# Kernel tuning notes

Hardware: AMD Instinct MI355X
Metric: run time of the kernel (lower is better)

The kernel has to match this reference:

```python
import math
import jax
import jax.numpy as jnp
from jax import lax
import numpy as np

D_MODEL = 1024
BATCH = 16
SEQ = 4096
DEPTH = 4

HEAD_DIM = 64
GRID_W = 64
EPS = 1e-6
NEG_INF = -1e30

NA_HEADS = 4
NA_KH_MAX = 8
NA_KW = 16

DIL_HEADS = 8
DIL_PATTERNS = ((128, 1), (512, 4), (2048, 16))
DIL_BLK = 128

MLA_HEADS = 4
MLA_Q_LORA = 384
MLA_KV_LORA = 256
MLA_NOPE = 64
MLA_ROPE = 32
MLA_V = 64
MLA_BLK = 128
ROPE_THETA = 10000.0

T5_BUCKETS = 32
T5_MAX_DIST = 1024

D_FF = 2816
CONV_W = 3

D_A = NA_HEADS * HEAD_DIM
D_B = DIL_HEADS * HEAD_DIM
D_C = MLA_HEADS * MLA_V
D_MIX = D_A + D_B + D_C
D_IN = 3 * D_A + 3 * D_B + MLA_Q_LORA + MLA_KV_LORA + MLA_ROPE
N_MOD = 6


def rms_norm(x, g):
    xf = x.astype(jnp.float32)
    y = xf * lax.rsqrt(jnp.mean(xf * xf, axis=-1, keepdims=True) + EPS)
    return (y * g.astype(jnp.float32)).astype(x.dtype)


def rope_tables(seq_len):
    inv_freq = jnp.asarray(ROPE_THETA ** (-np.arange(0, MLA_ROPE, 2, dtype=np.float32) / MLA_ROPE), jnp.float32)
    ang = jnp.arange(seq_len, dtype=jnp.float32)[:, None] * inv_freq[None, :]
    return jnp.cos(ang), jnp.sin(ang)


def apply_rope(x, cos, sin):
    half = x.shape[-1] // 2
    x1, x2 = x[..., :half], x[..., half:]
    c = cos[None, :, None, :].astype(x.dtype)
    s = sin[None, :, None, :].astype(x.dtype)
    return jnp.concatenate([x1 * c - x2 * s, x1 * s + x2 * c], axis=-1)


def neighbourhood_attention(q, k, v, rpb):
    B, S, H, Dh = q.shape
    rows = S // GRID_W
    kh = min(NA_KH_MAX, rows)
    qg = q.reshape(B, rows, GRID_W, H, Dh)
    kg = k.reshape(B, rows, GRID_W, H, Dh)
    vg = v.reshape(B, rows, GRID_W, H, Dh)
    col = np.arange(GRID_W)
    c_start = np.clip(col - NA_KW // 2, 0, GRID_W - NA_KW)
    c_idx = c_start[:, None] + np.arange(NA_KW)[None, :]
    d_col = c_idx - col[:, None] + (NA_KW - 1)
    row = np.arange(rows)
    r_start = np.clip(row - kh // 2, 0, rows - kh)
    d_row = r_start[:, None] + np.arange(kh)[None, :] - row[:, None] + (NA_KH_MAX - 1)
    scale = Dh ** -0.5

    def one_row(args):
        r, r0, dr = args
        q_r = lax.dynamic_index_in_dim(qg, r, axis=1, keepdims=False)
        k_r = lax.dynamic_slice_in_dim(kg, r0, kh, axis=1)[:, :, c_idx]
        v_r = lax.dynamic_slice_in_dim(vg, r0, kh, axis=1)[:, :, c_idx]
        bias = rpb[:, dr[:, None, None], d_col[None, :, :]]
        s = jnp.einsum("bwhd,biwjhd->bhwij", q_r, k_r).astype(jnp.float32) * scale
        s = s + jnp.transpose(bias, (0, 2, 1, 3)).astype(jnp.float32)[None]
        p = jax.nn.softmax(s.reshape(B, H, GRID_W, kh * NA_KW), axis=-1)
        p = p.reshape(B, H, GRID_W, kh, NA_KW).astype(v.dtype)
        return jnp.einsum("bhwij,biwjhd->bwhd", p, v_r)

    out = lax.map(one_row, (jnp.arange(rows, dtype=jnp.int32),
                            jnp.asarray(r_start, jnp.int32),
                            jnp.asarray(d_row, jnp.int32)))
    return jnp.transpose(out, (1, 0, 2, 3, 4)).reshape(B, S, H, Dh)


def t5_bucket(rel):
    nb = T5_BUCKETS // 2
    max_exact = nb // 2
    n = np.abs(rel)
    large = max_exact + (np.log(np.maximum(n, 1) / max_exact)
                         / math.log(T5_MAX_DIST / max_exact) * (nb - max_exact)).astype(np.int64)
    large = np.minimum(large, nb - 1)
    return (np.where(rel > 0, nb, 0) + np.where(n < max_exact, n, large)).astype(np.int32)


def dilated_branch(q, k, v, t5_table, window, dilation):
    B, S, H, Dh = q.shape
    d = dilation
    half = window // (2 * d)
    L = S // d
    nblk = -(-L // DIL_BLK)
    Lp = nblk * DIL_BLK
    kb_len = DIL_BLK + 2 * half

    def residue_major(t):
        return jnp.transpose(t.reshape(B, L, d, H, Dh), (0, 2, 1, 3, 4))

    qr = jnp.pad(residue_major(q), ((0, 0), (0, 0), (0, Lp - L), (0, 0), (0, 0)))
    qr = qr.reshape(B, d, nblk, DIL_BLK, H, Dh)
    kv_pad = ((0, 0), (0, 0), (half, Lp - L + half), (0, 0), (0, 0))
    k_idx = np.arange(nblk)[:, None] * DIL_BLK + np.arange(kb_len)[None, :]
    kr = jnp.take(jnp.pad(residue_major(k), kv_pad), k_idx, axis=2)
    vr = jnp.take(jnp.pad(residue_major(v), kv_pad), k_idx, axis=2)

    a = np.arange(DIL_BLK)[:, None]
    j = np.arange(kb_len)[None, :]
    rel_m = j - half - a
    m_key = np.arange(nblk)[:, None, None] * DIL_BLK + (j - half)[None]
    valid = (np.abs(rel_m) <= half)[None] & (m_key >= 0) & (m_key < L)
    bias = jnp.transpose(t5_table[t5_bucket(rel_m * d)], (2, 0, 1)).astype(jnp.float32)

    s = jnp.einsum("brnqhd,brnkhd->brnhqk", qr, kr).astype(jnp.float32) * (Dh ** -0.5)
    s = jnp.where(valid[None, None, :, None], s + bias, NEG_INF)
    lse = jax.nn.logsumexp(s, axis=-1)
    p = jnp.exp(s - lse[..., None]).astype(v.dtype)
    o = jnp.einsum("brnhqk,brnkhd->brnqhd", p, vr)
    o = o.reshape(B, d, Lp, H, Dh)[:, :, :L]
    o = jnp.transpose(o, (0, 2, 1, 3, 4)).reshape(B, S, H, Dh)
    lse = jnp.transpose(lse, (0, 1, 2, 4, 3)).reshape(B, d, Lp, H)[:, :, :L]
    lse = jnp.transpose(lse, (0, 2, 1, 3)).reshape(B, S, H)
    return o, lse


def dilated_attention(q, k, v, t5_table):
    outs, lses = [], []
    for window, dilation in DIL_PATTERNS:
        o, lse = dilated_branch(q, k, v, t5_table, window, dilation)
        outs.append(o)
        lses.append(lse)
    w = jax.nn.softmax(jnp.stack(lses, axis=0), axis=0)
    mixed = jnp.sum(w[..., None] * jnp.stack(outs, axis=0).astype(jnp.float32), axis=0)
    return mixed.astype(q.dtype)


def latent_attention(c_q, c_kv, k_rope_raw, g_q, g_kv, w_uq, w_ukv, cos, sin):
    B, S, _ = c_q.shape
    q = (rms_norm(c_q, g_q) @ w_uq).reshape(B, S, MLA_HEADS, MLA_NOPE + MLA_ROPE)
    q_nope, q_rope = q[..., :MLA_NOPE], apply_rope(q[..., MLA_NOPE:], cos, sin)
    kv = (rms_norm(c_kv, g_kv) @ w_ukv).reshape(B, S, MLA_HEADS, MLA_NOPE + MLA_V)
    k_nope, v = kv[..., :MLA_NOPE], kv[..., MLA_NOPE:]
    k_rope = apply_rope(k_rope_raw[:, :, None, :], cos, sin)[:, :, 0]
    nb = S // MLA_BLK
    scale = (MLA_NOPE + MLA_ROPE) ** -0.5

    def to_blocks(t):
        return jnp.moveaxis(t.reshape(B, nb, MLA_BLK, MLA_HEADS, t.shape[-1]), 1, 0)

    def one_block(args):
        qn, qr = args
        s = jnp.einsum("bqhd,bkhd->bhqk", qn, k_nope) + jnp.einsum("bqhd,bkd->bhqk", qr, k_rope)
        p = jax.nn.softmax(s.astype(jnp.float32) * scale, axis=-1).astype(v.dtype)
        return jnp.einsum("bhqk,bkhd->bqhd", p, v)

    o = lax.map(one_block, (to_blocks(q_nope), to_blocks(q_rope)))
    return jnp.moveaxis(o, 0, 1).reshape(B, S, MLA_HEADS * MLA_V)


def hybrid_mixer(h, w_in, rpb, t5_table, g_q, g_kv, w_uq, w_ukv, w_out, cos, sin):
    B, S, _ = h.shape
    z = h @ w_in
    bounds = [int(b) for b in np.cumsum([D_A, D_A, D_A, D_B, D_B, D_B, MLA_Q_LORA, MLA_KV_LORA])]
    q_a, k_a, v_a, q_b, k_b, v_b, c_q, c_kv, k_rope_raw = jnp.split(z, bounds, axis=-1)

    def heads(t, n):
        return t.reshape(B, S, n, HEAD_DIM)

    o_a = neighbourhood_attention(heads(q_a, NA_HEADS), heads(k_a, NA_HEADS),
                                  heads(v_a, NA_HEADS), rpb).reshape(B, S, D_A)
    o_b = dilated_attention(heads(q_b, DIL_HEADS), heads(k_b, DIL_HEADS),
                            heads(v_b, DIL_HEADS), t5_table).reshape(B, S, D_B)
    o_c = latent_attention(c_q, c_kv, k_rope_raw, g_q, g_kv, w_uq, w_ukv, cos, sin)
    return jnp.concatenate([o_a, o_b, o_c], axis=-1) @ w_out


def conv_ffn(h, w_up, conv_w, conv_b, w_down):
    S = h.shape[1]
    a, g = jnp.split(h @ w_up, 2, axis=-1)
    pad = CONV_W // 2
    gp = jnp.pad(g, ((0, 0), (pad, pad), (0, 0)))
    gc = conv_b
    for i in range(CONV_W):
        gc = gc + gp[:, i:i + S] * conv_w[i]
    return (jax.nn.gelu(gc) * a) @ w_down


def setup_inputs(seed: int = 0) -> dict:
    key = jax.random.key(seed)
    ks = jax.random.split(key, 20)

    def nrm(k, shape, s):
        return jax.random.normal(k, shape, jnp.float32) * s

    def gain(k, shape):
        return 1.0 + 0.05 * jax.random.normal(k, shape, jnp.float32)

    return {
        "x": nrm(ks[0], (BATCH, SEQ, D_MODEL), 1.0),
        "c": nrm(ks[1], (BATCH, D_MODEL), 1.0),
        "w_ada": nrm(ks[2], (DEPTH, D_MODEL, N_MOD * D_MODEL), 0.5 * D_MODEL ** -0.5),
        "b_ada": nrm(ks[3], (DEPTH, N_MOD * D_MODEL), 0.02),
        "g_pre_mix": gain(ks[4], (DEPTH, D_MODEL)),
        "g_post_mix": gain(ks[5], (DEPTH, D_MODEL)),
        "g_pre_ffn": gain(ks[6], (DEPTH, D_MODEL)),
        "g_post_ffn": gain(ks[7], (DEPTH, D_MODEL)),
        "w_in": nrm(ks[8], (DEPTH, D_MODEL, D_IN), D_MODEL ** -0.5),
        "na_rpb": nrm(ks[9], (DEPTH, NA_HEADS, 2 * NA_KH_MAX - 1, 2 * NA_KW - 1), 0.1),
        "t5_table": nrm(ks[10], (T5_BUCKETS, DIL_HEADS), 0.1),
        "mla_g_q": gain(ks[11], (DEPTH, MLA_Q_LORA)),
        "mla_g_kv": gain(ks[12], (DEPTH, MLA_KV_LORA)),
        "w_uq": nrm(ks[13], (DEPTH, MLA_Q_LORA, MLA_HEADS * (MLA_NOPE + MLA_ROPE)), MLA_Q_LORA ** -0.5),
        "w_ukv": nrm(ks[14], (DEPTH, MLA_KV_LORA, MLA_HEADS * (MLA_NOPE + MLA_V)), MLA_KV_LORA ** -0.5),
        "w_out": nrm(ks[15], (DEPTH, D_MIX, D_MODEL), D_MIX ** -0.5),
        "w_up": nrm(ks[16], (DEPTH, D_MODEL, 2 * D_FF), D_MODEL ** -0.5),
        "conv_w": nrm(ks[17], (DEPTH, CONV_W, D_FF), CONV_W ** -0.5),
        "conv_b": nrm(ks[18], (DEPTH, D_FF), 0.02),
        "w_down": nrm(ks[19], (DEPTH, D_FF, D_MODEL), D_FF ** -0.5),
    }


def reference(x, c, w_ada, b_ada, g_pre_mix, g_post_mix, g_pre_ffn, g_post_ffn, w_in, na_rpb,
              t5_table, mla_g_q, mla_g_kv, w_uq, w_ukv, w_out, w_up, conv_w, conv_b, w_down):
    S = x.shape[1]
    cos, sin = rope_tables(S)
    c_act = jax.nn.silu(c)
    for l in range(DEPTH):
        mod = c_act @ w_ada[l] + b_ada[l]
        sh1, sc1, g1, sh2, sc2, g2 = [m[:, None, :] for m in jnp.split(mod, N_MOD, axis=-1)]
        h = rms_norm(x, g_pre_mix[l]) * (1.0 + sc1) + sh1
        y = hybrid_mixer(h, w_in[l], na_rpb[l], t5_table, mla_g_q[l], mla_g_kv[l],
                         w_uq[l], w_ukv[l], w_out[l], cos, sin)
        x = x + g1 * rms_norm(y, g_post_mix[l])
        h = rms_norm(x, g_pre_ffn[l]) * (1.0 + sc2) + sh2
        y = conv_ffn(h, w_up[l], conv_w[l], conv_b[l], w_down[l])
        x = x + g2 * rms_norm(y, g_post_ffn[l])
    return x
```

## Files before the change

### kernel.hip

```cpp
#include <hip/hip_runtime.h>
#include <hip/hip_cooperative_groups.h>
#include <cstdint>
#include <cstdio>
namespace cg = cooperative_groups;

#define LAS __attribute__((address_space(3)))
typedef unsigned short bf16_t;
typedef short bf16x8 __attribute__((ext_vector_type(8)));
typedef short s16x4 __attribute__((ext_vector_type(4)));
typedef float f32x4 __attribute__((ext_vector_type(4)));
typedef float f32x2 __attribute__((ext_vector_type(2)));
typedef unsigned u32x4 __attribute__((ext_vector_type(4)));
typedef unsigned u32x2 __attribute__((ext_vector_type(2)));
typedef __bf16 bf16x2_t __attribute__((ext_vector_type(2)));

constexpr int DM = 1024, NB = 16, SEQ = 4096, MTOK = NB * SEQ, DEPTH = 4;
constexpr int DIN = 2976, ZLD = 3072, DFF = 2816;
constexpr int ZC_QA = 0, ZC_KA = 256, ZC_VA = 512, ZC_QB = 768, ZC_KB = 1280, ZC_VB = 1792, ZC_CQ = 2304, ZC_CKV = 2688, ZC_KR = 2944;
constexpr float EPS = 1e-6f, LOG2E = 1.4426950408889634f;
constexpr int NTHR = 512, NWAVE = 8;
constexpr int S64 = 160, S96 = 224;

constexpr size_t MiB = 1u << 20;
constexpr size_t WS_MOD = 0;
// ... 587 lines not shown
                unsigned char* wl = ws + WS_W + (size_t)l * WL_STRIDE;
                if (r < PZ_IN) *(u32x4*)(wl + WL_IN + (size_t)DIN * DM * 2 + (size_t)r * 16) = z4;
                else *(u32x4*)(wl + WL_UQ + (size_t)384 * 384 * 2 + (size_t)(r - PZ_IN) * 16) = z4;
            }
        }
        for (int it = bid * NTHR + tid; it < SEQ * 16; it += G * NTHR) {
            const int s = it >> 4, i = it & 15;
            const float invf = powf(10000.0f, -(float)(2 * i) / 32.0f);
            const float ang = (float)s * invf;
            const double t = (double)ang * 0.15915494309189535;
            const float fr = (float)(t - floor(t));
            cosT[it] = __builtin_amdgcn_cosf(fr); sinT[it] = __builtin_amdgcn_sinf(fr);
        }
        for (int it = bid * NTHR + tid; it < 3 * 8 * 129; it += G * NTHR) {
            const int p = it / (8 * 129), h = (it / 129) % 8, idx = it % 129, rel = idx - 64, n = rel < 0 ? -rel : rel;
            const int bk = (int)T5B[p][n] + (rel > 0 ? 16 : 0);
            lutg[(p * 8 + h) * 132 + idx] = P.in[I_T5][bk * 8 + h] * LOG2E;
        }
        __syncthreads();
        for (int pair = bid; pair < 96; pair += G) {
            const int l = pair / 24, nc = pair % 24, ks = wave;
#pragma unroll 4
            for (int e = lane; e < 2048; e += 64) { const int b = e >> 7, k = e & 127; const float cv = P.in[I_C][b * DM + ks * 128 + k]; scr[e] = cv / (1.0f + __expf(-cv)); }
            asm volatile("s_waitcnt lgkmcnt(0)" ::: "memory");
            f32x4 accm[16];
#pragma unroll
            for (int b = 0; b < 16; ++b) accm[b] = (f32x4){0.f, 0.f, 0.f, 0.f};
            const float* wp = P.in[I_WADA] + ((size_t)l * DM + ks * 128) * 6144 + nc * 256 + 4 * lane;
#pragma unroll 4
            for (int k = 0; k < 128; ++k) {
                const f32x4 w = *(const f32x4*)(wp + (size_t)k * 6144);
#pragma unroll
                for (int b = 0; b < 16; ++b) accm[b] = accm[b] + w * scr[b * 128 + k];
            }
            asm volatile("s_waitcnt lgkmcnt(0)" ::: "memory");
#pragma unroll
            for (int b = 0; b < 16; ++b) *(LAS f32x4*)(scr + b * 256 + 4 * lane) = accm[b];
            __syncthreads();
            const LAS float* part = (const LAS float*)lds;
#pragma unroll
            for (int j = 0; j < 8; ++j) {
                const int o = tid + NTHR * j, b = o >> 8, n = o & 255;
                float sum = P.in[I_BADA][l * 6144 + nc * 256 + n];
#pragma unroll
                for (int w = 0; w < 8; ++w) sum += part[w * 4096 + o];
                modp[((size_t)l * 16 + b) * 6144 + nc * 256 + n] = sum;
            }
            __syncthreads();
        }
    }
    GSYNC();
    { LOCAL_IDS
    for (int row = gw; row < MTOK; row += 4 * NGW)
        rowwise_rows<4>(row, NGW, P.in[I_X], nullptr, nullptr, 0, modp, nullptr, P.in[I_GPREMIX], 1024, 0, XN, lane);
    }
    GSYNC();

    for (int l = 0; l < DEPTH; ++l) {
        unsigned char* wl = ws + WS_W + (size_t)l * WL_STRIDE;
        const float* modl = modp + (size_t)l * 16 * 6144;
        {
            pg8::Gemm g{XN, (const bf16_t*)(wl + WL_IN), MTOK, ZLD, DM, DM}; pg8::StaticOrder S; S.init(MTOK, ZLD, G, bid);
            pg8::EpiStore E{Z, ZLD, ZLD, 1, cosT, sinT};
            pg8::gemm_phase(lds, g, S, E, wave_s);
        }
        GSYNC();
        {
            pg8::Gemm g{Z + ZC_CQ, (const bf16_t*)(wl + WL_UQ), MTOK, 512, 384, ZLD}; pg8::StaticOrder S; S.init(MTOK, 512, G, bid);
            pg8::EpiStore E{QB, 384, 384, 2, cosT, sinT};
            pg8::gemm_phase(lds, g, S, E, wave_s);
        }
        {
            pg8::Gemm g{Z + ZC_CKV, (const bf16_t*)(wl + WL_UKV), MTOK, 512, 256, ZLD}; pg8::StaticOrder S; S.init(MTOK, 512, G, bid);
            pg8::EpiStoreKV E{KVB, 512, Z + ZC_CKV};
            pg8::gemm_phase(lds, g, S, E, wave_s);
        }
        { LOCAL_IDS
        for (int row0 = gw; row0 < MTOK; row0 += 4 * NGW) {
            u32x4 v0[4], v1[4];
#pragma unroll
            for (int r = 0; r < 4; ++r) { const bf16_t* zr = Z + (size_t)(row0 + r * NGW) * ZLD + ZC_CQ; v0[r] = *(const u32x4*)(zr + 8 * lane);
                v1[r] = (u32x4){0u, 0u, 0u, 0u}; if (lane < 16) v1[r] = *(const u32x4*)(zr + 8 * (lane + 64)); }
#pragma unroll
            for (int r = 0; r < 4; ++r) {
                const u32x4 a = v0[r], c = v1[r];
                const float s0 = bflo(a.x) * bflo(a.x) + bfhi(a.x) * bfhi(a.x) + bflo(a.y) * bflo(a.y) + bfhi(a.y) * bfhi(a.y) + bflo(a.z) * bflo(a.z) + bfhi(a.z) * bfhi(a.z) + bflo(a.w) * bflo(a.w) + bfhi(a.w) * bfhi(a.w);
                const float s1 = bflo(c.x) * bflo(c.x) + bfhi(c.x) * bfhi(c.x) + bflo(c.y) * bflo(c.y) + bfhi(c.y) * bfhi(c.y) + bflo(c.z) * bflo(c.z) + bfhi(c.z) * bfhi(c.z) + bflo(c.w) * bflo(c.w) + bfhi(c.w) * bfhi(c.w);
                float sq = lane < 48 ? s0 : 0.f, sk = (lane < 48 ? 0.f : s0) + s1;
                sq = wave_sum(sq); sk = wave_sum(sk);
                if (lane == 0) { const int row = row0 + r * NGW; rq[row] = rsqrtf(sq * (1.0f / 384.0f) + EPS); rkv[row] = rsqrtf(sk * (1.0f / 256.0f) + EPS); }
            }
        } }
        {
            LOCAL_IDS
            LAS unsigned char* Kl = lds; LAS unsigned char* Vl = lds + 400 * S64; LAS float* biasL = (LAS float*)(lds + 2 * 400 * S64);
            const int i = lane & 15, g4 = lane >> 4, w16 = 16 * wave;
            const int per = (24 * 256 + G - 1) / G, u0 = bid * per, u1 = min(u0 + per, 24 * 256);
            u32x4 pk[6], pvv[6], pq[2][2];
            if (tid < S64) { unsigned zz = 0u; asm volatile("" : "+v"(zz)); const u32x4 z4 = {zz, zz, zz, zz}; *(LAS u32x4*)(Kl + 384 * S64 + tid * 16) = z4; *(LAS u32x4*)(Vl + 384 * S64 + tid * 16) = z4; }
            auto decode = [&](int unit, int& p, int& h, int& b, int& r, int& mb, int& dl) {
                const int ph = unit >> 8, rest = unit & 255; p = ph >> 3; h = ph & 7; b = rest >> 4; const int rm = rest & 15;
                dl = 2 * p; const int nmb = 16 >> dl; r = rm / nmb; mb = rm % nmb; };
            auto issue = [&](int unit) {
                int p, h, b, r, mb, dl; decode(unit, p, h, b, r, mb, dl);
                const int L = SEQ >> dl;
                const bf16_t* zb = Z + (size_t)b * SEQ * ZLD + 64 * h;
#pragma unroll
                for (int it = 0; it < 6; ++it) {
                    const int c = tid + NTHR * it, row = c >> 3, ch = c & 7, mk = 256 * mb - 64 + row;
                    pk[it] = (u32x4){0u, 0u, 0u, 0u}; pvv[it] = (u32x4){0u, 0u, 0u, 0u};
                    if (mk >= 0 && mk < L) { const bf16_t* src = zb + (size_t)((mk << dl) + r) * ZLD + 8 * ch; pk[it] = *(const u32x4*)(src + ZC_KB); pvv[it] = *(const u32x4*)(src + ZC_VB); }
                }
#pragma unroll
                for (int t = 0; t < 2; ++t) { const int tq = ((256 * mb + 128 * t + w16 + i) << dl) + r;
                    const bf16_t* qp = zb + (size_t)tq * ZLD + ZC_QB + 8 * g4; pq[t][0] = *(const u32x4*)qp; pq[t][1] = *(const u32x4*)(qp + 32); }
            };
            auto commit = [&]() {
#pragma unroll
                for (int it = 0; it < 6; ++it) { const int c = tid + NTHR * it, row = c >> 3, ch = c & 7;
                    *(LAS u32x4*)(Kl + row * S64 + ch * 16) = pk[it]; *(LAS u32x4*)(Vl + row * S64 + ch * 16) = pvv[it]; }
            };
            int cur_ph = -1;
            issue(min(u0, 24 * 256 - 1));
            for (int unit = u0; unit < u1; ++unit) {
                int p, h, b, r, mb, dl; decode(unit, p, h, b, r, mb, dl);
                const int L = SEQ >> dl, nmb = 16 >> dl;
                commit();
                if ((unit >> 8) != cur_ph) {
                    cur_ph = unit >> 8;
                    const float* lg = lutg + cur_ph * 132;
                    for (int e = tid; e < 2560; e += NTHR) { const int st = e >> 9, ln = (e >> 3) & 63, jj = e & 7;
                        const int rel = 32 * st + 4 * (ln >> 4) + (jj & 3) + 16 * (jj >> 2) - 64 - (ln & 15); const bool ok = (rel >= -64) && (rel <= 64);
                        biasL[e] = ok ? lg[min(max(rel + 64, 0), 128)] : -INFINITY; }
                }
                bf16x8 qf[2][1][2]; f32x4 o[2][1][4]; float mr[2][1], lr[2][1];
#pragma unroll
                for (int t = 0; t < 2; ++t) {
                    qf[t][0][0] = __builtin_bit_cast(bf16x8, scale_bf8(pq[t][0], 0.125f * LOG2E)); qf[t][0][1] = __builtin_bit_cast(bf16x8, scale_bf8(pq[t][1], 0.125f * LOG2E));
                    mr[t][0] = 0.f; lr[t][0] = 0.f;
#pragma unroll
                    for (int db = 0; db < 4; ++db) o[t][0][db] = (f32x4){0.f, 0.f, 0.f, 0.f};
                }
                __syncthreads();
                if (unit + 1 < u1) issue(unit + 1);
                const bool edge = (mb == 0) || (mb == nmb - 1);
#pragma unroll 1
                for (int st = 0; st < 5; ++st) {
                    auto bm = [&](f32x4& s0, f32x4& s1, int kb, int) {
                        const LAS f32x4* bp = (const LAS f32x4*)(biasL + (st * 64 + lane) * 8);
                        s0 = s0 + bp[0]; s1 = s1 + bp[1];
                        if (edge) {
#pragma unroll
                            for (int j = 0; j < 4; ++j) { const int mk0 = 256 * mb - 64 + kb + 4 * g4 + j, mk1 = mk0 + 16;
                                if (mk0 < 0 || mk0 >= L) s0[j] = -INFINITY; if (mk1 < 0 || mk1 >= L) s1[j] = -INFINITY; }
                        }
                    };
#pragma unroll
                    for (int t = 0; t < 2; ++t) attn_step<2, 1, S64>(Kl, Vl, 128 * t + w16 + 32 * st, qf[t], o[t], mr[t], lr[t], lane, bm);
                }
#pragma unroll
                for (int t = 0; t < 2; ++t) {
                    const int tq = ((256 * mb + 128 * t + w16 + i) << dl) + r;
                    float lt = lr[t][0]; lt += __shfl_xor(lt, 16); lt += __shfl_xor(lt, 32);
                    const float inv = 1.0f / lt;
                    bf16_t* op = PART + ((size_t)p * MTOK + (size_t)b * SEQ + tq) * 512 + 64 * h + 4 * g4;
#pragma unroll
                    for (int db = 0; db < 4; ++db) { u32x2 w; w.x = pk2(o[t][0][db][0] * inv, o[t][0][db][1] * inv); w.y = pk2(o[t][0][db][2] * inv, o[t][0][db][3] * inv); *(u32x2*)(op + 16 * db) = w; }
                    if (g4 == 0) lse[((size_t)p * MTOK + (size_t)b * SEQ + tq) * 8 + h] = mr[t][0] + __log2f(lt);
                }
                __syncthreads();
            }
        }
        GSYNC();
        {
            LOCAL_IDS
            constexpr int KB_BYTES = 128 * S96, BUF_BYTES = 128 * S96 + 128 * S64;
            const int i = lane & 15, g4 = lane >> 4;
            const float qscale = 0.10206207261596575f * LOG2E;
            for (int unit = bid; unit < 1024; unit += G) {
                const int b = unit >> 6, h = (unit >> 4) & 3, qb = unit & 15;
                const size_t tb = (size_t)b * SEQ;
                bf16x8 qf[2][3];
#pragma unroll
                for (int t = 0; t < 2; ++t) { const size_t row = tb + qb * 256 + 32 * wave + 16 * t + i; const float sc = rq[row] * qscale;
                    const bf16_t* qp = QB + row * 384 + 96 * h + 8 * g4;
#pragma unroll
                    for (int ks = 0; ks < 3; ++ks) qf[t][ks] = load_q(qp + 32 * ks, sc); }
                f32x4 o[2][4];
#pragma unroll
                for (int t = 0; t < 2; ++t)
#pragma unroll
                    for (int db = 0; db < 4; ++db) o[t][db] = (f32x4){0.f, 0.f, 0.f, 0.f};
                unsigned doff[6]; unsigned dz = 0u;
#pragma unroll
                for (int j = 0; j < 6; ++j) {
                    const int pc = wave + 8 * j;
                    if (pc < 28) { const int off = pc * 1024 + lane * 16, row = off / S96, col = off - row * S96;
                        if (col >= 128 && col < 192) { doff[j] = (unsigned)(row * (ZLD * 2) + (col - 128)); dz |= 1u << j; }
                        else doff[j] = (unsigned)(row * 1024 + (col < 128 ? col : 0)); }
                    else { const int off = (pc - 28) * 1024 + lane * 16, row = off / S64, col = off - row * S64;
                        doff[j] = (unsigned)(row * 1024 + 128 + (col < 128 ? col : 0)); }
                }
                auto dma = [&](int c, int buf) {
                    const size_t key0 = tb + (size_t)c * 128;
                    const char* kvb = (const char*)(KVB + key0 * 512 + 128 * h);
                    const char* zkr = (const char*)(Z + key0 * ZLD + ZC_KR);
#pragma unroll
                    for (int j = 0; j < 6; ++j) {
                        const int pc = wave + 8 * j;
                        const char* src = (((dz >> j) & 1u) ? zkr : kvb) + doff[j];
                        __builtin_amdgcn_global_load_lds((const unsigned*)src, (LAS unsigned*)(lds + buf * BUF_BYTES + pc * 1024), 16, 0, 0);
                    }
                };
                constexpr float THR = 8.0f;
                bf16x8 kf[6]; f32x4 s0[2], s1[2], negm[2], lacc[2];
                const bf16x8 ones = {0x3f80, 0x3f80, 0x3f80, 0x3f80, 0x3f80, 0x3f80, 0x3f80, 0x3f80};
#pragma unroll
                for (int t = 0; t < 2; ++t) { negm[t] = (f32x4){0.f, 0.f, 0.f, 0.f}; lacc[t] = (f32x4){0.f, 0.f, 0.f, 0.f}; }
                auto kload = [&](LAS const unsigned char* Kl, int kb) {
                    LAS const unsigned char* kp = Kl + (kb + i) * S96 + g4 * 16;
#pragma unroll
                    for (int ks = 0; ks < 3; ++ks) { kf[2 * ks] = *(LAS const bf16x8*)(kp + ks * 64); kf[2 * ks + 1] = *(LAS const bf16x8*)(kp + 16 * S96 + ks * 64); }
                };
                auto qkm = [&]() {
#pragma unroll
                    for (int t = 0; t < 2; ++t) {
                        s0[t] = __builtin_amdgcn_mfma_f32_16x16x32_bf16(kf[0], qf[t][0], negm[t], 0, 0, 0);
                        s1[t] = __builtin_amdgcn_mfma_f32_16x16x32_bf16(kf[1], qf[t][0], negm[t], 0, 0, 0);
                    }
#pragma unroll
                    for (int ks = 1; ks < 3; ++ks)
#pragma unroll
                        for (int t = 0; t < 2; ++t) {
                            s0[t] = __builtin_amdgcn_mfma_f32_16x16x32_bf16(kf[2 * ks], qf[t][ks], s0[t], 0, 0, 0);
                            s1[t] = __builtin_amdgcn_mfma_f32_16x16x32_bf16(kf[2 * ks + 1], qf[t][ks], s1[t], 0, 0, 0);
                        }
                };
                auto smpv = [&](LAS const unsigned char* vp) {
                    bf16x8 pb[2];
#pragma unroll
                    for (int t = 0; t < 2; ++t) {
                        float mx = __builtin_fmaxf(__builtin_fmaxf(s0[t][0], s0[t][1]), s0[t][2]);
                        mx = __builtin_fmaxf(__builtin_fmaxf(mx, s0[t][3]), s1[t][0]);
                        mx = __builtin_fmaxf(__builtin_fmaxf(mx, s1[t][1]), s1[t][2]);
                        mx = __builtin_fmaxf(mx, s1[t][3]);
                        if (__any(mx > THR)) {
                            mx = fmaxf(mx, __shfl_xor(mx, 16)); mx = fmaxf(mx, __shfl_xor(mx, 32));
                            const float dl = fmaxf(mx, 0.f);
                            const float alpha = __builtin_amdgcn_exp2f(-dl);
                            negm[t] = negm[t] - dl;
                            lacc[t] = lacc[t] * alpha;
#pragma unroll
                            for (int db = 0; db < 4; ++db) o[t][db] = o[t][db] * alpha;
                            s0[t] = s0[t] - dl; s1[t] = s1[t] - dl;
                        }
                        u32x4 w;
                        w.x = pk2(__builtin_amdgcn_exp2f(s0[t][0]), __builtin_amdgcn_exp2f(s0[t][1])); w.y = pk2(__builtin_amdgcn_exp2f(s0[t][2]), __builtin_amdgcn_exp2f(s0[t][3]));
                        w.z = pk2(__builtin_amdgcn_exp2f(s1[t][0]), __builtin_amdgcn_exp2f(s1[t][1])); w.w = pk2(__builtin_amdgcn_exp2f(s1[t][2]), __builtin_amdgcn_exp2f(s1[t][3]));
                        pb[t] = __builtin_bit_cast(bf16x8, w);
                    }
#pragma unroll
                    for (int t = 0; t < 2; ++t) lacc[t] = __builtin_amdgcn_mfma_f32_16x16x32_bf16(ones, pb[t], lacc[t], 0, 0, 0);
#pragma unroll
                    for (int db = 0; db < 4; ++db) {
                        const s16x4 lo = vtr(vp + db * 32), hi = vtr(vp + 16 * S64 + db * 32);
                        const bf16x8 va = {lo[0], lo[1], lo[2], lo[3], hi[0], hi[1], hi[2], hi[3]};
#pragma unroll
                        for (int t = 0; t < 2; ++t) o[t][db] = __builtin_amdgcn_mfma_f32_16x16x32_bf16(va, pb[t], o[t][db], 0, 0, 0);
                    }
                };
#define MLA_VP(VL, KBV) ((VL) + ((KBV) + 4 * g4 + (i >> 2)) * S64 + (i & 3) * 8)
#define MLA_STEP(KLN, KBN, VL, KBV) do { kload(KLN, KBN); __builtin_amdgcn_sched_barrier(0); smpv(MLA_VP(VL, KBV)); qkm(); __builtin_amdgcn_sched_barrier(0); } while (0)
                dma(0, 0); dma(1, 1);
                asm volatile("s_waitcnt vmcnt(0)" ::: "memory"); __syncthreads();
                kload(lds, 0); qkm();
                int bc = 0;
                for (int c = 0; c < 32; ++c) {
                    const int bn = (bc == 2) ? 0 : bc + 1, bp = (bc == 0) ? 2 : bc - 1;
                    LAS const unsigned char* Kl = lds + bc * BUF_BYTES; LAS const unsigned char* Vl = Kl + KB_BYTES;
                    MLA_STEP(Kl, 32, Vl, 0);
                    MLA_STEP(Kl, 64, Vl, 32);
                    MLA_STEP(Kl, 96, Vl, 64);
                    asm volatile("s_waitcnt vmcnt(0)" ::: "memory");
                    __syncthreads();
                    if (c + 2 < 32) dma(c + 2, bp);
                    if (c + 1 < 32) { MLA_STEP(lds + bn * BUF_BYTES, 0, Vl, 96); }
                    else { smpv(MLA_VP(Vl, 96)); }
                    bc = bn;
                }
#undef MLA_STEP
#undef MLA_VP
                __syncthreads();
#pragma unroll
                for (int t = 0; t < 2; ++t) {
                    const float inv = 1.0f / lacc[t][0];
                    bf16_t* op = OB + (tb + qb * 256 + 32 * wave + 16 * t + i) * DM + 768 + 64 * h + 4 * g4;
#pragma unroll
                    for (int db = 0; db < 4; ++db) { u32x2 w; w.x = pk2(o[t][db][0] * inv, o[t][db][1] * inv); w.y = pk2(o[t][db][2] * inv, o[t][db][3] * inv); *(u32x2*)(op + 16 * db) = w; }
                }
            }
        }
        {
            LOCAL_IDS
            LAS unsigned char* Kl = lds; LAS unsigned char* Vl = lds + 2 * 128 * S64; LAS float* lutl = (LAS float*)(lds + 4 * 128 * S64);
            const int i = lane & 15, g4 = lane >> 4, hh = wave >> 2, ct = wave & 3;
            const int cbase = ct == 0 ? 0 : (ct == 1 ? 8 : (ct == 2 ? 24 : 32));
            const float* rpb = P.in[I_RPB] + (size_t)l * 4 * 465;
            for (int e = tid; e < 1860; e += NTHR) lutl[e] = rpb[e] * LOG2E;
            int bid2 = bid; asm volatile("" : "+s"(bid2));
            const int per = (2048 + G - 1) / G, u0 = min(bid2 * per, 2047), u1 = min(bid2 * per + per, 2048), nf = (u1 - u0) * 4;
            const int qc = 16 * ct + i, cs = min(max(qc - 8, 0), 48);
            u32x4 pk[4], pvv[4], pq[2];
            auto issue = [&](int f) {
                const int unit = u0 + (f >> 2), c = f & 3, b = unit >> 7, rr = (unit >> 1) & 63, hp = unit & 1;
                const int r0 = min(max(rr - 4, 0), 56), tk0 = (r0 + 2 * c) * 64;
                const bf16_t* zb = Z + (size_t)b * SEQ * ZLD;
#pragma unroll
                for (int it = 0; it < 4; ++it) {
                    const int e = tid + NTHR * it, h2 = e >> 10, row = (e >> 3) & 127, ch = e & 7;
                    const bf16_t* src = zb + (size_t)(tk0 + row) * ZLD + 64 * (2 * hp + h2) + 8 * ch;
                    pk[it] = *(const u32x4*)(src + ZC_KA); pvv[it] = *(const u32x4*)(src + ZC_VA);
                }
                if (c == 0) { const bf16_t* qp = zb + (size_t)(rr * 64 + qc) * ZLD + ZC_QA + 64 * (2 * hp + hh) + 8 * g4; pq[0] = *(const u32x4*)qp; pq[1] = *(const u32x4*)(qp + 32); }
            };
            auto commit = [&]() {
#pragma unroll
                for (int it = 0; it < 4; ++it) { const int e = tid + NTHR * it, h2 = e >> 10, row = (e >> 3) & 127, ch = e & 7;
                    *(LAS u32x4*)(Kl + (h2 * 128 + row) * S64 + ch * 16) = pk[it]; *(LAS u32x4*)(Vl + (h2 * 128 + row) * S64 + ch * 16) = pvv[it]; }
            };
            bf16x8 qf[1][2]; f32x4 o[1][4]; float mr[1] = {0.f}, lr[1] = {0.f};
            qf[0][0] = (bf16x8){0, 0, 0, 0, 0, 0, 0, 0}; qf[0][1] = qf[0][0];
#pragma unroll
            for (int db = 0; db < 4; ++db) o[0][db] = (f32x4){0.f, 0.f, 0.f, 0.f};
            issue(0);
            for (int f = 0; f < nf; ++f) {
                const int unit = u0 + (f >> 2), c = f & 3, b = unit >> 7, rr = (unit >> 1) & 63, hp = unit & 1, head = 2 * hp + hh;
                const int r0 = min(max(rr - 4, 0), 56);
                commit();
                if (c == 0) {
                    qf[0][0] = __builtin_bit_cast(bf16x8, scale_bf8(pq[0], 0.125f * LOG2E)); qf[0][1] = __builtin_bit_cast(bf16x8, scale_bf8(pq[1], 0.125f * LOG2E));
                    mr[0] = 0.f; lr[0] = 0.f;
#pragma unroll
                    for (int db = 0; db < 4; ++db) o[0][db] = (f32x4){0.f, 0.f, 0.f, 0.f};
                }
                __syncthreads();
                if (f + 1 < nf) issue(f + 1);
#pragma unroll
                for (int kr = 0; kr < 2; ++kr) {
                    const int dr = (r0 + 2 * c + kr) - rr + 7;
                    const LAS float* lrow = lutl + head * 465 + dr * 31;
                    auto bm = [&](f32x4& s0, f32x4& s1, int, int) {
#pragma unroll
                        for (int j = 0; j < 4; ++j) {
                            { const int kc = cbase + 4 * g4 + j; const bool ok = (kc >= cs) && (kc < cs + 16); const int idx = min(max(kc - qc + 15, 0), 30);
                              s0[j] = ok ? s0[j] + lrow[idx] : -INFINITY; }
                            { const int kc = cbase + 16 + 4 * g4 + j; const bool ok = (kc >= cs) && (kc < cs + 16); const int idx = min(max(kc - qc + 15, 0), 30);
                              s1[j] = ok ? s1[j] + lrow[idx] : -INFINITY; }
                        }
                    };
                    attn_step<2, 1, S64>(Kl + hh * 128 * S64, Vl + hh * 128 * S64, kr * 64 + cbase, qf, o, mr, lr, lane, bm);
                }
                if (c == 3) {
                    float lt = lr[0]; lt += __shfl_xor(lt, 16); lt += __shfl_xor(lt, 32);
                    const float inv = 1.0f / lt;
                    bf16_t* op = OB + ((size_t)b * SEQ + rr * 64 + qc) * DM + 64 * head + 4 * g4;
#pragma unroll
                    for (int db = 0; db < 4; ++db) { u32x2 w; w.x = pk2(o[0][db][0] * inv, o[0][db][1] * inv); w.y = pk2(o[0][db][2] * inv, o[0][db][3] * inv); *(u32x2*)(op + 16 * db) = w; }
                }
                __syncthreads();
            }
        }
        { LOCAL_IDS
        const int h = lane >> 3;
        for (int row0 = gw; row0 < MTOK; row0 += 4 * NGW) {
            u32x4 pa[4], pb_[4], pc[4]; float l0[4], l1[4], l2[4];
#pragma unroll
            for (int r = 0; r < 4; ++r) { const size_t row = (size_t)(row0 + r * NGW);
                l0[r] = lse[((size_t)0 * MTOK + row) * 8 + h]; l1[r] = lse[((size_t)1 * MTOK + row) * 8 + h]; l2[r] = lse[((size_t)2 * MTOK + row) * 8 + h];
                pa[r] = *(const u32x4*)(PART + ((size_t)0 * MTOK + row) * 512 + 8 * lane);
                pb_[r] = *(const u32x4*)(PART + ((size_t)1 * MTOK + row) * 512 + 8 * lane);
                pc[r] = *(const u32x4*)(PART + ((size_t)2 * MTOK + row) * 512 + 8 * lane); }
#pragma unroll
            for (int r = 0; r < 4; ++r) {
                const float mx = fmaxf(l0[r], fmaxf(l1[r], l2[r]));
                float w0 = __builtin_amdgcn_exp2f(l0[r] - mx), w1 = __builtin_amdgcn_exp2f(l1[r] - mx), w2 = __builtin_amdgcn_exp2f(l2[r] - mx);
                const float inv = 1.0f / (w0 + w1 + w2); w0 *= inv; w1 *= inv; w2 *= inv;
                const u32x4 a = pa[r], bq = pb_[r], cq = pc[r];
                u32x4 o;
                o.x = pk2(w0 * bflo(a.x) + w1 * bflo(bq.x) + w2 * bflo(cq.x), w0 * bfhi(a.x) + w1 * bfhi(bq.x) + w2 * bfhi(cq.x));
                o.y = pk2(w0 * bflo(a.y) + w1 * bflo(bq.y) + w2 * bflo(cq.y), w0 * bfhi(a.y) + w1 * bfhi(bq.y) + w2 * bfhi(cq.y));
                o.z = pk2(w0 * bflo(a.z) + w1 * bflo(bq.z) + w2 * bflo(cq.z), w0 * bfhi(a.z) + w1 * bfhi(bq.z) + w2 * bfhi(cq.z));
                o.w = pk2(w0 * bflo(a.w) + w1 * bflo(bq.w) + w2 * bflo(cq.w), w0 * bfhi(a.w) + w1 * bfhi(bq.w) + w2 * bfhi(cq.w));
                *(u32x4*)(OB + (size_t)(row0 + r * NGW) * DM + 256 + 8 * lane) = o;
            }
        } }
        GSYNC();
        {
            pg8::Gemm g{OB, (const bf16_t*)(wl + WL_OUT), MTOK, DM, DM, DM}; pg8::StaticOrder S; S.init(MTOK, DM, G, bid);
            float* xs = (float*)(ws + WS_XSLOT); unsigned* xc = (unsigned*)(ws + WS_XCNT); const int q0 = (l * 2 + 0) * 2;
            pg8::EpiNorm E{(l == 0 ? P.in[I_X] : P.out), P.out, XN, P.in[I_GPOSTMIX] + l * DM, P.in[I_GPREFFN] + l * DM, modl, 2048, 4096, 3072,
                           xs + (size_t)q0 * MTOK * 4, xc + (size_t)q0 * 256 * 64, xs + (size_t)(q0 + 1) * MTOK * 4, xc + (size_t)(q0 + 1) * 256 * 64, lds + 131072};
            pg8::gemm_phase(lds, g, S, E, wave_s);
        }
        GSYNC();
        {
            pg8::Gemm g{XN, (const bf16_t*)(wl + WL_UP) + (size_t)DFF * DM, MTOK, DFF, DM, DM}; pg8::StaticOrder S; S.init(MTOK, DFF, G, bid);
            pg8::EpiStore16 E{GB, DFF};
            pg8::gemm_phase(lds, g, S, E, wave_s);
        }
        GSYNC();
        {
            pg8::Gemm g{XN, (const bf16_t*)(wl + WL_UP), MTOK, DFF, DM, DM}; pg8::StaticOrder S; S.init(MTOK, DFF, G, bid);
            pg8::EpiGate E{HID, GB, P.in[I_CONVW] + (size_t)l * 3 * DFF, P.in[I_CONVB] + (size_t)l * DFF};
            pg8::gemm_phase(lds, g, S, E, wave_s);
        }
        GSYNC();
        {
            pg8::Gemm g{HID, (const bf16_t*)(wl + WL_DOWN), MTOK, DM, DFF, DFF}; pg8::StaticOrder S; S.init(MTOK, DM, G, bid);
            float* xs = (float*)(ws + WS_XSLOT); unsigned* xc = (unsigned*)(ws + WS_XCNT); const int q0 = (l * 2 + 1) * 2;
            const int ln = (l + 1 < DEPTH) ? l + 1 : l;
            pg8::EpiNorm E{P.out, P.out, (l + 1 < DEPTH) ? XN : nullptr, P.in[I_GPOSTFFN] + l * DM, P.in[I_GPREMIX] + ln * DM, modl, 5120, (ln - l) * 16 * 6144 + 1024, (ln - l) * 16 * 6144,
                           xs + (size_t)q0 * MTOK * 4, xc + (size_t)q0 * 256 * 64, xs + (size_t)(q0 + 1) * MTOK * 4, xc + (size_t)(q0 + 1) * 256 * 64, lds + 131072};
            pg8::gemm_phase(lds, g, S, E, wave_s);
        }
        if (l + 1 < DEPTH) GSYNC();
    }
}

extern "C" void kernel_launch(void* const* d_in, const int* in_sizes, int n_in, void* d_out, int out_size, void* d_ws, size_t ws_size, hipStream_t stream) {
    static int grid_blocks = 0;
    if (grid_blocks == 0) {
        if (n_in != 20 || ws_size < WS_END) { fprintf(stderr, "kernel_launch: unexpected n_in %d or ws_size %zu\n", n_in, ws_size); grid_blocks = -1; return; }
        int dev = 0, cus = 0, per_cu = 0;
        hipGetDevice(&dev);
        hipDeviceGetAttribute(&cus, hipDeviceAttributeMultiprocessorCount, dev);
        if (hipFuncSetAttribute((const void*)fwd_megakernel, hipFuncAttributeMaxDynamicSharedMemorySize, LDS_BYTES) != hipSuccess) fprintf(stderr, "kernel_launch: hipFuncSetAttribute failed\n");
        hipOccupancyMaxActiveBlocksPerMultiprocessor(&per_cu, (const void*)fwd_megakernel, NTHR, LDS_BYTES);
        (void)hipGetLastError();
        if (per_cu < 1) { fprintf(stderr, "kernel_launch: occupancy query gives %d\n", per_cu); per_cu = 1; }
        grid_blocks = 256;
        if (cus < 256) fprintf(stderr, "kernel_launch: device has %d CUs, this kernel needs 256\n", cus);
    }
    if (grid_blocks < 0) return;
    Params p{};
    for (int i = 0; i < 20; ++i) p.in[i] = (const float*)d_in[i];
    p.out = (float*)d_out; p.ws = (unsigned char*)d_ws;
    void* args[] = {&p};
    hipError_t e = hipLaunchCooperativeKernel((const void*)fwd_megakernel, dim3(grid_blocks), dim3(NTHR), args, LDS_BYTES, stream);
    if (e != hipSuccess) fprintf(stderr, "cooperative launch failed: %s (grid %d)\n", hipGetErrorString(e), grid_blocks);
}
```

Baseline: 12.11 ms.

## Double-buffer neighbourhood attention K/V via direct global-to-LDS loads with lazy rescaling

```diff
diff --git a/kernel.hip b/kernel.hip
--- a/kernel.hip
+++ b/kernel.hip
@@ -913,7 +913,8 @@
         }
         {
             LOCAL_IDS
-            LAS unsigned char* Kl = lds; LAS unsigned char* Vl = lds + 2 * 128 * S64; LAS float* lutl = (LAS float*)(lds + 4 * 128 * S64);
+            constexpr int NREG = 2 * 128 * 128, NBUF = 2 * NREG;
+            LAS float* lutl = (LAS float*)(lds + 2 * NBUF);
             const int i = lane & 15, g4 = lane >> 4, hh = wave >> 2, ct = wave & 3;
             const int cbase = ct == 0 ? 0 : (ct == 1 ? 8 : (ct == 2 ? 24 : 32));
             const float* rpb = P.in[I_RPB] + (size_t)l * 4 * 465;
@@ -921,65 +922,97 @@
             int bid2 = bid; asm volatile("" : "+s"(bid2));
             const int per = (2048 + G - 1) / G, u0 = min(bid2 * per, 2047), u1 = min(bid2 * per + per, 2048), nf = (u1 - u0) * 4;
             const int qc = 16 * ct + i, cs = min(max(qc - 8, 0), 48);
-            u32x4 pk[4], pvv[4], pq[2];
-            auto issue = [&](int f) {
+            const int xk0 = ((g4) ^ (i & 7)) * 16, xk1 = ((4 + g4) ^ (i & 7)) * 16;
+            int xv[4], bidx[8]; unsigned okm = 0u;
+#pragma unroll
+            for (int db = 0; db < 4; ++db) xv[db] = ((2 * db + ((i & 3) >> 1)) ^ ((4 * g4 + (i >> 2)) & 7)) * 16 + (i & 1) * 8;
+#pragma unroll
+            for (int jj = 0; jj < 8; ++jj) { const int kc = cbase + 16 * (jj >> 2) + 4 * g4 + (jj & 3); const bool ok = (kc >= cs) && (kc < cs + 16);
+                bidx[jj] = min(max(kc - qc + 15, 0), 30); okm |= (ok ? 1u : 0u) << jj; }
+            const int csrc = (lane & 7) ^ (lane >> 3);
+            u32x4 pq[2];
+            auto stage = [&](int f, int buf) {
                 const int unit = u0 + (f >> 2), c = f & 3, b = unit >> 7, rr = (unit >> 1) & 63, hp = unit & 1;
                 const int r0 = min(max(rr - 4, 0), 56), tk0 = (r0 + 2 * c) * 64;
                 const bf16_t* zb = Z + (size_t)b * SEQ * ZLD;
 #pragma unroll
-                for (int it = 0; it < 4; ++it) {
-                    const int e = tid + NTHR * it, h2 = e >> 10, row = (e >> 3) & 127, ch = e & 7;
-                    const bf16_t* src = zb + (size_t)(tk0 + row) * ZLD + 64 * (2 * hp + h2) + 8 * ch;
-                    pk[it] = *(const u32x4*)(src + ZC_KA); pvv[it] = *(const u32x4*)(src + ZC_VA);
+                for (int j = 0; j < 8; ++j) {
+                    const int pc = wave + 8 * j, q = pc & 31, h2 = q >> 4, row = 8 * (q & 15) + (lane >> 3);
+                    const bf16_t* src = zb + (size_t)(tk0 + row) * ZLD + (pc < 32 ? ZC_KA : ZC_VA) + 64 * (2 * hp + h2) + 8 * csrc;
+                    __builtin_amdgcn_global_load_lds((const unsigned*)src, (LAS unsigned*)(lds + buf * NBUF + pc * 1024), 16, 0, 0);
                 }
                 if (c == 0) { const bf16_t* qp = zb + (size_t)(rr * 64 + qc) * ZLD + ZC_QA + 64 * (2 * hp + hh) + 8 * g4; pq[0] = *(const u32x4*)qp; pq[1] = *(const u32x4*)(qp + 32); }
             };
-            auto commit = [&]() {
-#pragma unroll
-                for (int it = 0; it < 4; ++it) { const int e = tid + NTHR * it, h2 = e >> 10, row = (e >> 3) & 127, ch = e & 7;
-                    *(LAS u32x4*)(Kl + (h2 * 128 + row) * S64 + ch * 16) = pk[it]; *(LAS u32x4*)(Vl + (h2 * 128 + row) * S64 + ch * 16) = pvv[it]; }
-            };
-            bf16x8 qf[1][2]; f32x4 o[1][4]; float mr[1] = {0.f}, lr[1] = {0.f};
-            qf[0][0] = (bf16x8){0, 0, 0, 0, 0, 0, 0, 0}; qf[0][1] = qf[0][0];
-#pragma unroll
-            for (int db = 0; db < 4; ++db) o[0][db] = (f32x4){0.f, 0.f, 0.f, 0.f};
-            issue(0);
+            bf16x8 qf0 = {0, 0, 0, 0, 0, 0, 0, 0}, qf1 = qf0; f32x4 o[4]; float mr = 0.f, lr = 0.f;
+#pragma unroll
+            for (int db = 0; db < 4; ++db) o[db] = (f32x4){0.f, 0.f, 0.f, 0.f};
+            constexpr float THR = 8.0f;
+            stage(0, 0);
             for (int f = 0; f < nf; ++f) {
+                const int buf = f & 1;
                 const int unit = u0 + (f >> 2), c = f & 3, b = unit >> 7, rr = (unit >> 1) & 63, hp = unit & 1, head = 2 * hp + hh;
                 const int r0 = min(max(rr - 4, 0), 56);
-                commit();
+                asm volatile("s_waitcnt vmcnt(0)" ::: "memory");
                 if (c == 0) {
-                    qf[0][0] = __builtin_bit_cast(bf16x8, scale_bf8(pq[0], 0.125f * LOG2E)); qf[0][1] = __builtin_bit_cast(bf16x8, scale_bf8(pq[1], 0.125f * LOG2E));
-                    mr[0] = 0.f; lr[0] = 0.f;
-#pragma unroll
-                    for (int db = 0; db < 4; ++db) o[0][db] = (f32x4){0.f, 0.f, 0.f, 0.f};
+                    qf0 = __builtin_bit_cast(bf16x8, scale_bf8(pq[0], 0.125f * LOG2E)); qf1 = __builtin_bit_cast(bf16x8, scale_bf8(pq[1], 0.125f * LOG2E));
+                    mr = 0.f; lr = 0.f;
+#pragma unroll
+                    for (int db = 0; db < 4; ++db) o[db] = (f32x4){0.f, 0.f, 0.f, 0.f};
                 }
                 __syncthreads();
-                if (f + 1 < nf) issue(f + 1);
+                if (f + 1 < nf) stage(f + 1, buf ^ 1);
+                LAS const unsigned char* Kb = lds + buf * NBUF + hh * (128 * 128); LAS const unsigned char* Vb = Kb + NREG;
 #pragma unroll
                 for (int kr = 0; kr < 2; ++kr) {
+                    const int kb = kr * 64 + cbase;
                     const int dr = (r0 + 2 * c + kr) - rr + 7;
                     const LAS float* lrow = lutl + head * 465 + dr * 31;
-                    auto bm = [&](f32x4& s0, f32x4& s1, int, int) {
-#pragma unroll
-                        for (int j = 0; j < 4; ++j) {
-                            { const int kc = cbase + 4 * g4 + j; const bool ok = (kc >= cs) && (kc < cs + 16); const int idx = min(max(kc - qc + 15, 0), 30);
-                              s0[j] = ok ? s0[j] + lrow[idx] : -INFINITY; }
-                            { const int kc = cbase + 16 + 4 * g4 + j; const bool ok = (kc >= cs) && (kc < cs + 16); const int idx = min(max(kc - qc + 15, 0), 30);
-                              s1[j] = ok ? s1[j] + lrow[idx] : -INFINITY; }
-                        }
-                    };
-                    attn_step<2, 1, S64>(Kl + hh * 128 * S64, Vl + hh * 128 * S64, kr * 64 + cbase, qf, o, mr, lr, lane, bm);
+                    LAS const unsigned char* kp = Kb + (kb + i) * 128;
+                    const bf16x8 a00 = *(LAS const bf16x8*)(kp + xk0), a10 = *(LAS const bf16x8*)(kp + 16 * 128 + xk0);
+                    const bf16x8 a01 = *(LAS const bf16x8*)(kp + xk1), a11 = *(LAS const bf16x8*)(kp + 16 * 128 + xk1);
+                    const float nm = -mr;
+                    f32x4 s0 = {nm, nm, nm, nm}, s1 = s0;
+                    s0 = __builtin_amdgcn_mfma_f32_16x16x32_bf16(a00, qf0, s0, 0, 0, 0); s1 = __builtin_amdgcn_mfma_f32_16x16x32_bf16(a10, qf0, s1, 0, 0, 0);
+                    s0 = __builtin_amdgcn_mfma_f32_16x16x32_bf16(a01, qf1, s0, 0, 0, 0); s1 = __builtin_amdgcn_mfma_f32_16x16x32_bf16(a11, qf1, s1, 0, 0, 0);
+#pragma unroll
+                    for (int j = 0; j < 4; ++j) {
+                        s0[j] = ((okm >> j) & 1u) ? s0[j] + lrow[bidx[j]] : -INFINITY;
+                        s1[j] = ((okm >> (4 + j)) & 1u) ? s1[j] + lrow[bidx[4 + j]] : -INFINITY;
+                    }
+                    float mx = fmaxf(fmaxf(fmaxf(s0[0], s0[1]), fmaxf(s0[2], s0[3])), fmaxf(fmaxf(s1[0], s1[1]), fmaxf(s1[2], s1[3])));
+                    if (__any(mx > THR)) {
+                        mx = fmaxf(mx, __shfl_xor(mx, 16)); mx = fmaxf(mx, __shfl_xor(mx, 32));
+                        const float dlt = fmaxf(mx, 0.f);
+                        const float alpha = __builtin_amdgcn_exp2f(-dlt);
+                        mr += dlt; lr *= alpha;
+#pragma unroll
+                        for (int db = 0; db < 4; ++db) o[db] = o[db] * alpha;
+                        s0 = s0 - dlt; s1 = s1 - dlt;
+                    }
+                    float p0[4], p1[4]; float ps = 0.f;
+#pragma unroll
+                    for (int j = 0; j < 4; ++j) { p0[j] = __builtin_amdgcn_exp2f(s0[j]); p1[j] = __builtin_amdgcn_exp2f(s1[j]); ps += p0[j] + p1[j]; }
+                    lr += ps;
+                    u32x4 w; w.x = pk2(p0[0], p0[1]); w.y = pk2(p0[2], p0[3]); w.z = pk2(p1[0], p1[1]); w.w = pk2(p1[2], p1[3]);
+                    const bf16x8 pb = __builtin_bit_cast(bf16x8, w);
+                    LAS const unsigned char* vp = Vb + (kb + 4 * g4 + (i >> 2)) * 128;
+#pragma unroll
+                    for (int db = 0; db < 4; ++db) {
+                        const s16x4 lo = vtr(vp + xv[db]), hi = vtr(vp + 16 * 128 + xv[db]);
+                        const bf16x8 va = {lo[0], lo[1], lo[2], lo[3], hi[0], hi[1], hi[2], hi[3]};
+                        o[db] = __builtin_amdgcn_mfma_f32_16x16x32_bf16(va, pb, o[db], 0, 0, 0);
+                    }
                 }
                 if (c == 3) {
-                    float lt = lr[0]; lt += __shfl_xor(lt, 16); lt += __shfl_xor(lt, 32);
+                    float lt = lr; lt += __shfl_xor(lt, 16); lt += __shfl_xor(lt, 32);
                     const float inv = 1.0f / lt;
                     bf16_t* op = OB + ((size_t)b * SEQ + rr * 64 + qc) * DM + 64 * head + 4 * g4;
 #pragma unroll
-                    for (int db = 0; db < 4; ++db) { u32x2 w; w.x = pk2(o[0][db][0] * inv, o[0][db][1] * inv); w.y = pk2(o[0][db][2] * inv, o[0][db][3] * inv); *(u32x2*)(op + 16 * db) = w; }
-                }
-                __syncthreads();
-            }
+                    for (int db = 0; db < 4; ++db) { u32x2 w; w.x = pk2(o[db][0] * inv, o[db][1] * inv); w.y = pk2(o[db][2] * inv, o[db][3] * inv); *(u32x2*)(op + 16 * db) = w; }
+                }
+            }
+            asm volatile("s_waitcnt vmcnt(0)" ::: "memory");
+            __syncthreads();
         }
         { LOCAL_IDS
         const int h = lane >> 3;
```

Result: no change. 12.03 ms (-0.7%).
